# Optimization experiments

Hardware: AMD Instinct MI355X
Metric: run time of the kernel (lower is better)

The kernel has to match this reference:

```python
import math
import jax
import jax.numpy as jnp
from jax import lax

D_MODEL = 1024
BATCH = 8
SEQ = 2048
DEPTH = 2
DEC_BATCH = 128
DEC_SEQ = 4
PAST_LEN = 16384

HEAD_DIM = 64
N_MIXERS = 4
HEADS = D_MODEL // (N_MIXERS * HEAD_DIM)
RET_DK = HEAD_DIM
RET_DV = HEAD_DIM
GLA_DK = HEAD_DIM // 2
GLA_DV = HEAD_DIM
GLA_GATE_RANK = 16
GLA_GATE_NORM = 16.0
HG_DK = HEAD_DIM
HG_DV = HEAD_DIM
GDN_DK = HEAD_DIM
GDN_DV = HEAD_DIM
CONV_W = 4
GDN_CONV_CH = HEADS * (2 * GDN_DK + GDN_DV)
MIX_WIDTH = HEADS * (RET_DV + GLA_DV + HG_DV + GDN_DV)
D_FF = ((8 * D_MODEL // 3 + 127) // 128) * 128
CHUNK = 64
ROPE_BASE = 10000.0
LN_EPS = 1e-5
RMS_EPS = 1e-6
ALPHA = (2.0 * DEPTH) ** 0.25
DEEPNORM_BETA = (8.0 * DEPTH) ** -0.25
N_MOD = 9
MIX_COLS = (
    HEADS * RET_DK, HEADS * RET_DK, HEADS * RET_DV, HEADS * RET_DV,
    HEADS * GLA_DK, HEADS * GLA_DK, HEADS * GLA_DV, GLA_GATE_RANK, HEADS * GLA_DV,
    HEADS * HG_DK, HEADS * HG_DK, HEADS * HG_DV, HEADS * HG_DV,
    GDN_CONV_CH, HEADS, HEADS, HEADS * GDN_DV,
)
IN_COLS = sum(MIX_COLS)


def _layer_norm(x, g, b):
    xf = x.astype(jnp.float32)
    mu = jnp.mean(xf, axis=-1, keepdims=True)
    var = jnp.mean(jnp.square(xf - mu), axis=-1, keepdims=True)
    y = (xf - mu) * lax.rsqrt(var + LN_EPS)
    return (y * g.astype(jnp.float32) + b.astype(jnp.float32)).astype(x.dtype)


def _rms(x, g=None):
    xf = x.astype(jnp.float32)
    y = xf * lax.rsqrt(jnp.mean(jnp.square(xf), axis=-1, keepdims=True) + RMS_EPS)
    return y if g is None else y * g.astype(jnp.float32)


def _l2norm(x):
    xf = x.astype(jnp.float32)
    return xf * lax.rsqrt(jnp.sum(jnp.square(xf), axis=-1, keepdims=True) + RMS_EPS)


def _rotary(x, pos):
    half = x.shape[-1] // 2
    inv = ROPE_BASE ** (-jnp.arange(half, dtype=jnp.float32) / half)
    ang = pos[:, None] * inv[None, :]
    cos = jnp.cos(ang)[None, :, None, :]
    sin = jnp.sin(ang)[None, :, None, :]
    x1, x2 = x[..., :half], x[..., half:]
    return jnp.concatenate([x1 * cos - x2 * sin, x1 * sin + x2 * cos], axis=-1)


def _swiglu(h, wi, wo):
    a, b = jnp.split(h @ wi, 2, axis=-1)
    return (jax.nn.silu(a) * b) @ wo


def _split_cols(t):
    out, start = [], 0
    for w in MIX_COLS:
        out.append(t[..., start:start + w])
        start += w
    return out


def _chunking(T):
    c = min(CHUNK, T)
    return c, -(-T // c) * c


def _prep(t, tp, c):
    t = jnp.swapaxes(t, 1, 2).astype(jnp.float32)
    b, h, T, d = t.shape
    t = jnp.pad(t, ((0, 0), (0, 0), (0, tp - T), (0, 0)))
    return jnp.moveaxis(t.reshape(b, h, tp // c, c, d), 2, 0)


def _unchunk(o, T):
    nc, b, h, c, d = o.shape
    o = jnp.moveaxis(o, 0, 2).reshape(b, h, nc * c, d)[:, :, :T]
    return jnp.swapaxes(o, 1, 2)


def _gla_scan(q, k, v, g, s0):
    T = q.shape[1]
    c, tp = _chunking(T)
    xs = tuple(_prep(t, tp, c) for t in (q, k, v, g))
    causal = jnp.tril(jnp.ones((c, c), dtype=bool))[:, :, None]

    def step(S, inp):
        qc, kc, vc, gc = inp
        G = jnp.cumsum(gc, axis=2)
        diff = G[:, :, :, None, :] - G[:, :, None, :, :]
        decay = jnp.where(causal, jnp.exp(jnp.where(causal, diff, 0.0)), 0.0)
        att = jnp.einsum('bhtd,bhsd,bhtsd->bhts', qc, kc, decay)
        o = att @ vc + (qc * jnp.exp(G)) @ S
        gl = G[:, :, -1:, :]
        S = jnp.exp(gl[:, :, 0, :, None]) * S + jnp.einsum('bhsd,bhsv->bhdv', kc * jnp.exp(gl - G), vc)
        return S, o

    s, o = lax.scan(step, s0.astype(jnp.float32), xs)
    return _unchunk(o, T), s.astype(s0.dtype)


def _gdn_scan(q, k, v, beta, g, s0):
    T = q.shape[1]
    c, tp = _chunking(T)
    xs = tuple(_prep(t, tp, c) for t in (q, k, v, beta[..., None], g[..., None]))
    incl = jnp.tril(jnp.ones((c, c), dtype=bool))
    strict = jnp.tril(jnp.ones((c, c), dtype=bool), -1)
    eye = jnp.eye(c, dtype=jnp.float32)

    def step(S, inp):
        qc, kc, vc, bc, gc = inp
        G = jnp.cumsum(gc, axis=2)
        diff = G - jnp.swapaxes(G, -1, -2)
        L = jnp.where(incl, jnp.exp(jnp.where(incl, diff, 0.0)), 0.0)
        a = jnp.where(strict, bc * (kc @ jnp.swapaxes(kc, -1, -2)) * L, 0.0)
        tm = eye + a
        u = lax.linalg.triangular_solve(tm, bc * vc, left_side=True, lower=True, unit_diagonal=True)
        w = lax.linalg.triangular_solve(tm, bc * jnp.exp(G) * kc, left_side=True, lower=True, unit_diagonal=True)
        delta = u - w @ S
        o = ((qc @ jnp.swapaxes(kc, -1, -2)) * L) @ delta + (qc * jnp.exp(G)) @ S
        gl = G[:, :, -1:, :]
        S = jnp.exp(gl) * S + jnp.swapaxes(kc * jnp.exp(gl - G), -1, -2) @ delta
        return S, o

    s, o = lax.scan(step, s0.astype(jnp.float32), xs)
    return _unchunk(o, T), s.astype(s0.dtype)


def _causal_conv(u, buf, w):
    T = u.shape[1]
    up = jnp.concatenate([buf.astype(u.dtype), u], axis=1)
    out = sum(up[:, i:i + T] * w[i] for i in range(CONV_W))
    return out, up[:, -(CONV_W - 1):].astype(buf.dtype)


def _token_mixing(h, pos, lb_l, st, l, p):
    B, T, _ = h.shape
    f32 = jnp.float32
    ret_s, gla_s, hg_s, gdn_s, conv_s = st
    (rq, rk, rv, rg, aq, ak, av, alr, ag, hq, hf, hi, hg, dqkv, db, da, dg) = _split_cols(h @ p['w_in'][l])
    heads = lambda t: t.reshape(B, T, HEADS, -1)

    q = _rotary(heads(rq).astype(f32), pos)
    k = _rotary(heads(rk).astype(f32), pos) * RET_DK ** -0.5
    ret_decay = jnp.log(1.0 - 2.0 ** (-5.0 - jnp.arange(HEADS, dtype=f32)))
    g = jnp.broadcast_to(ret_decay[:, None], (B, T, HEADS, RET_DK))
    o_ret, ret_s = _gla_scan(q, k, heads(rv), g, ret_s)
    o_ret = _rms(o_ret) * jax.nn.silu(heads(rg).astype(f32))

    gk = jax.nn.log_sigmoid((alr @ p['gla_wg'][l] + p['gla_bg'][l]).astype(f32)) / GLA_GATE_NORM
    o_gla, gla_s = _gla_scan(heads(aq).astype(f32) * GLA_DK ** -0.5, heads(ak), heads(av), heads(gk), gla_s)
    o_gla = _rms(o_gla, p['gla_norm'][l]) * jax.nn.silu(heads(ag).astype(f32))

    zf = heads(hf.astype(f32))
    lbh = lb_l.reshape(HEADS, HG_DK)
    log_f = jnp.log(lbh + (1.0 - lbh) * jax.nn.sigmoid(zf))
    k_h = (1.0 - lbh) * jax.nn.sigmoid(-zf)
    q_h = jax.nn.silu(heads(hq).astype(f32)) * HG_DK ** -0.5
    o_hg, hg_s = _gla_scan(q_h, k_h, heads(hi), log_f, hg_s)
    o_hg = _rms(o_hg, p['hg_norm'][l]) * jax.nn.silu(heads(hg).astype(f32))

    u, conv_s = _causal_conv(dqkv, conv_s, p['gdn_conv'][l])
    u = jax.nn.silu(u)
    uq, uk, uv = jnp.split(u, [HEADS * GDN_DK, 2 * HEADS * GDN_DK], axis=-1)
    q_d = _l2norm(heads(uq)) * GDN_DK ** -0.5
    k_d = _l2norm(heads(uk))
    beta = jax.nn.sigmoid(db.astype(f32))
    g_d = -jnp.exp(p['gdn_a_log'][l].astype(f32)) * jax.nn.softplus(da.astype(f32) + p['gdn_dt_bias'][l].astype(f32))
    o_gdn, gdn_s = _gdn_scan(q_d, k_d, heads(uv), beta, g_d, gdn_s)
    o_gdn = _rms(o_gdn, p['gdn_norm'][l]) * jax.nn.silu(heads(dg).astype(f32))

    o = jnp.concatenate([t.reshape(B, T, -1) for t in (o_ret, o_gla, o_hg, o_gdn)], axis=-1).astype(h.dtype)
    return o @ p['w_out'][l], (ret_s, gla_s, hg_s, gdn_s, conv_s)


def _layer(x, c, pos, l, st, p, lb):
    mod = jax.nn.silu(c) @ p['ada_w'][l] + p['ada_b'][l]
    sh1, sc1, gt1, sh2, sc2, gt2, sh3, sc3, gt3 = jnp.split(mod[:, None, :], N_MOD, axis=-1)
    h = x * (1.0 + sc1) + sh1
    x = _layer_norm(ALPHA * x + 0.5 * (1.0 + gt1) * _swiglu(h, p['ffn1_wi'][l], p['ffn1_wo'][l]),
                    p['ln_g'][l, 0], p['ln_b'][l, 0])
    h = x * (1.0 + sc2) + sh2
    m, new_st = _token_mixing(h, pos, lb[l], st, l, p)
    x = _layer_norm(ALPHA * x + (1.0 + gt2) * m, p['ln_g'][l, 1], p['ln_b'][l, 1])
    h = x * (1.0 + sc3) + sh3
    x = _layer_norm(ALPHA * x + 0.5 * (1.0 + gt3) * _swiglu(h, p['ffn2_wi'][l], p['ffn2_wo'][l]),
                    p['ln_g'][l, 2], p['ln_b'][l, 2])
    return x, new_st


def _trunk(x, c, pos, states, p, lb):
    new = []
    for l in range(DEPTH):
        x, st = _layer(x, c, pos, l, tuple(s[l] for s in states), p, lb)
        new.append(st)
    return x, tuple(jnp.stack([n[i] for n in new]) for i in range(len(states)))


def setup_inputs(seed: int = 0) -> dict:
    key = jax.random.key(seed)
    ks = jax.random.split(key, 32)
    f32 = jnp.float32
    d = D_MODEL

    def nrm(k, shape, s):
        return jax.random.normal(k, shape, f32) * s

    u_a = jax.random.uniform(ks[26], (DEPTH, HEADS), f32, 1.0, 16.0)
    u_dt = jax.random.uniform(ks[27], (DEPTH, HEADS), f32)
    dt = jnp.exp(u_dt * (math.log(0.1) - math.log(0.001)) + math.log(0.001))
    return {
        'x_prompt': nrm(ks[0], (BATCH, SEQ, d), 1.0),
        'x_sample': nrm(ks[1], (DEC_BATCH, DEC_SEQ, d), 1.0),
        'state_ret': nrm(ks[2], (DEPTH, DEC_BATCH, HEADS, RET_DK, RET_DV), 0.5),
        'state_gla': nrm(ks[3], (DEPTH, DEC_BATCH, HEADS, GLA_DK, GLA_DV), 0.5),
        'state_hgrn': nrm(ks[4], (DEPTH, DEC_BATCH, HEADS, HG_DK, HG_DV), 0.5),
        'state_gdn': nrm(ks[5], (DEPTH, DEC_BATCH, HEADS, GDN_DK, GDN_DV), 0.5),
        'state_gdn_conv': nrm(ks[6], (DEPTH, DEC_BATCH, CONV_W - 1, GDN_CONV_CH), 1.0),
        'c_prompt': nrm(ks[7], (BATCH, d), 1.0),
        'c_sample': nrm(ks[8], (DEC_BATCH, d), 1.0),
        'ada_w': nrm(ks[9], (DEPTH, d, N_MOD * d), 0.1 * d ** -0.5),
        'ada_b': nrm(ks[10], (DEPTH, N_MOD * d), 0.02),
        'ln_g': 1.0 + nrm(ks[11], (DEPTH, 3, d), 0.02),
        'ln_b': nrm(ks[12], (DEPTH, 3, d), 0.02),
        'ffn1_wi': nrm(ks[13], (DEPTH, d, 2 * D_FF), d ** -0.5),
        'ffn1_wo': nrm(ks[14], (DEPTH, D_FF, d), D_FF ** -0.5 * DEEPNORM_BETA),
        'ffn2_wi': nrm(ks[15], (DEPTH, d, 2 * D_FF), d ** -0.5),
# ... rest of the reference not shown
```

## Files before the change

kernel.hip:

```cpp
#include <hip/hip_runtime.h>
#include <hip/hip_cooperative_groups.h>
#include <cstdio>
#include <cstdint>
namespace cg = cooperative_groups;
namespace pg8 {
#define PG8_LAS __attribute__((address_space(3)))
typedef unsigned short bf16_t;
typedef short bf16x8 __attribute__((ext_vector_type(8)));
typedef float f32x4 __attribute__((ext_vector_type(4)));
typedef unsigned u32x4 __attribute__((ext_vector_type(4)));
constexpr int BM = 256, BK = 64, HALF = 128, HTB = HALF * BK * 2  , STAGE_BYTES = 8 * HTB, NXCD = 8, WGM = 8;

__host__ __device__ __forceinline__ int lds_byte(int r, int c) { const int st = (r >> 4) * 2 + (c >> 5), rr = r & 15, cc = c & 31, ob = rr * 64 + cc * 2; return st * 1024 + (ob ^ (((ob >> 9) & 1) << 5)); }
__host__ __device__ __forceinline__ void stage_rc(int b, int& R, int& C) { const int st = b / 1024, sb = b % 1024, swz = sb ^ (((sb >> 9) & 1) << 5); R = (st >> 1) * 16 + swz / 64; C = (st & 1) * 32 + (swz % 64) / 2; }
__host__ __device__ __forceinline__ int perm32(int rho) { const int n = rho >> 4, i = rho & 15; return 8 * (i >> 2) + 4 * n + (i & 3); }

struct Unit { int pm, pn, k0, nt; };
struct Gemm { const bf16_t* A; const bf16_t* Bt; int M, N, K; };

struct StaticOrder {
    int nM, nN, nwg, G, c, ntf;
    __host__ __device__ void init(int M, int N, int G_, int c_, int K_ = 1024) { nM = M / BM; nN = N / BM; nwg = nM * nN; G = G_; c = c_; ntf = K_ / BK; }
    __host__ __device__ bool next(int i, Unit& u) const {
        const long L = (long)i * G + c; if (L >= nwg) return false;
// ... 291 lines not shown
    XcdBarrier b; b.bar = bar; b.x = xb_xcc_id(); b.st = st;
    if (threadIdx.x == 0) (void)xb_add(&bar[XB_XCNT(b.x)], 1u);
    return b;
}
__device__ __forceinline__ void xcd_barrier_complete(unsigned* bar, unsigned x, unsigned& nloc, unsigned& nx) {
    const unsigned G = gridDim.x * gridDim.y * gridDim.z;
    unsigned sum, cnt, mine, sp = 0u;
    for (;;) {
        sum = 0u; cnt = 0u; mine = 0u;
#pragma unroll
        for (unsigned j = 0; j < 16; ++j) { const unsigned c = xb_ld(&bar[XB_XCNT(j)]); sum += c; cnt += (c > 0u) ? 1u : 0u; mine = (j == x) ? c : mine; }
        if (sum == G) break;
        __builtin_amdgcn_s_sleep(1);
        if ((++sp & 255u) == 0u) { if (xb_ld(&bar[XB_TMO])) break; if (sp > XB_SPIN_CAP) { atomicAdd(&bar[XB_TMO], 1u); break; } }
    }
    nloc = mine > 0u ? mine : 1u; nx = cnt > 0u ? cnt : 1u;
}

__device__ __forceinline__ void xcd_barrier(const XcdBarrier& b) {
    asm volatile("s_waitcnt vmcnt(0)" ::: "memory");
    __syncthreads();
    if (threadIdx.x == 0) {
        unsigned* bar = b.bar;
        __builtin_amdgcn_s_waitcnt(0);
        unsigned nloc = b.st[0], nx = b.st[1];
        if (nloc == 0u) { xcd_barrier_complete(bar, b.x, nloc, nx); b.st[0] = nloc; b.st[1] = nx; }
        const unsigned old = xb_add(&bar[XB_XSUB(b.x)], 1u);
        const unsigned gen = old / nloc;
        if (old + 1u == (gen + 1u) * nloc) {
            __builtin_amdgcn_fence(__ATOMIC_RELEASE, "agent");
            asm volatile("s_waitcnt vmcnt(0)" ::: "memory");
            const unsigned og = xb_add(&bar[XB_TOP], 1u);
            const unsigned tg = og / nx;
            if (og + 1u == (tg + 1u) * nx) xb_add(&bar[XB_TOPGEN], 1u);
            else XB_SPIN(xb_ld(&bar[XB_TOPGEN]) == tg, bar);
            __builtin_amdgcn_fence(__ATOMIC_ACQUIRE, "agent");
            xb_add(&bar[XB_XGEN(b.x)], 1u);
            asm volatile("s_waitcnt vmcnt(0)" ::: "memory");
        } else {
            XB_SPIN(xb_ld(&bar[XB_XGEN(b.x)]) == gen, bar);
            __builtin_amdgcn_fence(__ATOMIC_ACQUIRE, "agent");
            asm volatile("s_waitcnt vmcnt(0)" ::: "memory");
        }
    }
    __syncthreads();
}

constexpr int MISC_OFF = LDS_BYTES - 256;
__device__ __forceinline__ void grid_bar(const Args& args, LAS unsigned char* lds) {
    XcdBarrier b; b.bar = (unsigned*)fresh_ptr(args.ws); b.x = xb_xcc_id(); b.st = (volatile LAS unsigned*)(lds + MISC_OFF);
    xcd_barrier(b);
}

namespace pg8 {
struct EpiSwiglu {
    static constexpr bool PERM = true, AFTER_DRAIN = false;
    bf16_t* O; int ldc;
    __device__ __forceinline__ void operator()(const f32x4 (&acc)[2][2][4][2], const Unit& u, int wr, int wc, int fr, int fq) const {
        const int row0 = u.pm * BM + wr * 64 + fr, col0 = u.pn * 128 + wc * 32 + 8 * fq;
#pragma unroll
        for (int ai = 0; ai < 2; ++ai)
#pragma unroll
            for (int m = 0; m < 4; ++m) {
                bf16_t* rowp = O + (size_t)(row0 + ai * HALF + m * 16) * ldc + col0;
                float h[8];
#pragma unroll
                for (int n = 0; n < 2; ++n)
#pragma unroll
                    for (int j = 0; j < 4; ++j) {
                        const float a = acc[ai][0][m][n][j], b = acc[ai][1][m][n][j];
                        const float e = __builtin_amdgcn_exp2f(-1.44269504f * a);
                        h[n * 4 + j] = a * __builtin_amdgcn_rcpf(1.0f + e) * b;
                    }
                u32x4 w; w.x = cvt_pk_bf16(h[0], h[1]); w.y = cvt_pk_bf16(h[2], h[3]); w.z = cvt_pk_bf16(h[4], h[5]); w.w = cvt_pk_bf16(h[6], h[7]);
                *(u32x4*)rowp = w;
            }
    }
};
struct EpiPlain {
    static constexpr bool PERM = true, AFTER_DRAIN = false;
    bf16_t* O; int ldc;
    __device__ __forceinline__ void operator()(const f32x4 (&acc)[2][2][4][2], const Unit& u, int wr, int wc, int fr, int fq) const {
        const int row0 = u.pm * BM + wr * 64 + fr, col0 = u.pn * BM + wc * 32 + 8 * fq;
#pragma unroll
        for (int ai = 0; ai < 2; ++ai)
#pragma unroll
            for (int m = 0; m < 4; ++m) {
                bf16_t* rowp = O + (size_t)(row0 + ai * HALF + m * 16) * ldc + col0;
#pragma unroll
                for (int bj = 0; bj < 2; ++bj) { const f32x4 v0 = acc[ai][bj][m][0], v1 = acc[ai][bj][m][1];
                    u32x4 w; w.x = cvt_pk_bf16(v0[0], v0[1]); w.y = cvt_pk_bf16(v0[2], v0[3]); w.z = cvt_pk_bf16(v1[0], v1[1]); w.w = cvt_pk_bf16(v1[2], v1[3]);
                    *(u32x4*)(rowp + bj * HALF) = w; }
            }
    }
};
struct EpiRes {
    static constexpr bool PERM = false, AFTER_DRAIN = false;
    float* X; float* PART; const float* gate; float scale; int ntf;
    __device__ __forceinline__ void operator()(const f32x4 (&acc)[2][2][4][2], const Unit& u, int wr, int wc, int fr, int fq) const {
        const int col0 = u.pn * BM + wc * 32 + 4 * fq;
        const bool full = (u.nt == ntf);
        float* pbase = PART + (size_t)(u.k0 / SplitOrder::PK) * (512 * 1024);
#pragma unroll
        for (int ai = 0; ai < 2; ++ai)
#pragma unroll
            for (int m = 0; m < 4; ++m) {
                const int r = u.pm * BM + ai * HALF + wr * 64 + m * 16 + fr;
                const int bi = r < 16384 ? (r >> 11) : 8 + ((r - 16384) >> 2);
                const float* gp = gate + (size_t)bi * 9216;
                float* xo = full ? X + (size_t)r * 1024 : pbase + (size_t)(r - 16384) * 1024;
#pragma unroll
                for (int bj = 0; bj < 2; ++bj)
#pragma unroll
                    for (int n = 0; n < 2; ++n) {
                        const int c = col0 + bj * HALF + n * 16;
                        const f32x4 gv = *(const f32x4*)(gp + c);
                        f32x4 o = (gv * scale + scale) * acc[ai][bj][m][n];
                        if (full) o += *(const f32x4*)(xo + c);
                        *(f32x4*)(xo + c) = o;
                    }
                asm volatile("" ::: "memory");
            }
    }
};
struct EpiMod {
    static constexpr bool PERM = false, AFTER_DRAIN = false;
    float* MODp; const float* ada_b;
    __device__ __forceinline__ void operator()(const f32x4 (&acc)[2][2][4][2], const Unit& u, int wr, int wc, int fr, int fq) const {
        const int col0 = u.pn * BM + wc * 32 + 4 * fq;
        const int l = (u.pn * BM) / 9216;
#pragma unroll
        for (int ai = 0; ai < 2; ++ai)
#pragma unroll
            for (int m = 0; m < 4; ++m) {
                const int r = u.pm * BM + ai * HALF + wr * 64 + m * 16 + fr;
                if (r < 136) {
#pragma unroll
                    for (int bj = 0; bj < 2; ++bj)
#pragma unroll
                        for (int n = 0; n < 2; ++n) {
                            const int c = col0 + bj * HALF + n * 16;
                            const f32x4 o = acc[ai][bj][m][n] + *(const f32x4*)(ada_b + c);
                            *(f32x4*)(MODp + (size_t)(l * 136 + r) * 9216 + (c - l * 9216)) = o;
                        }
                }
            }
    }
};
}

__device__ __forceinline__ void transpose_item(const float* W, int K, int N, bf16* WT, int dest_row0, LAS float* scr, int k0, int n0, int lane) {
    const int nn = n0 + (lane & 31); const bool ok = nn < N;
#pragma unroll 8
    for (int i = 0; i < 32; ++i) { const int kk = 2 * i + (lane >> 5); scr[kk * 33 + (lane & 31)] = ok ? W[(size_t)(k0 + kk) * N + nn] : 0.f; }
    LDS_WAIT();
    const int c = lane & 7;
#pragma unroll
    for (int j = 0; j < 4; ++j) { const int n = (lane >> 3) + 8 * j; const LAS float* s = scr + (8 * c) * 33 + n;
        v4u o; o.x = pk2(s[0 * 33], s[1 * 33]); o.y = pk2(s[2 * 33], s[3 * 33]); o.z = pk2(s[4 * 33], s[5 * 33]); o.w = pk2(s[6 * 33], s[7 * 33]);
        *(v4u*)(WT + (size_t)(dest_row0 + n) * K + k0 + 8 * c) = o; }
    LDS_WAIT();
}

__device__ __forceinline__ void p0_prologue(const Args& args, LAS unsigned char* lds_) {
    const Ctx C = make_ctx(args, lds_);
    LAS float* scr = (LAS float*)(C.lds + C.wave * 16384);
    constexpr int I_WI = 16 * 176, I_WO = 44 * 32, I_WIN = 16 * 121, I_WOUT = 16 * 32, I_ADA = 16 * 288;
    constexpr int I_LAYER = 2 * I_WI + 2 * I_WO + I_WIN + I_WOUT + I_ADA;
    for (int it = C.gw; it < 2 * I_LAYER; it += C.NGW) {
        const int l = it / I_LAYER; int r = it - l * I_LAYER;
        unsigned char* wl = C.ws + WS_W + (size_t)l * W_LAYER;
        if (r < 2 * (I_WI + I_WO)) {
            const int f = r / (I_WI + I_WO); r -= f * (I_WI + I_WO);
            if (r < I_WI) {
                const int kb = r / 176, nb = r % 176, n0 = nb * 32;
                const int half = n0 / DFF, j = n0 - half * DFF, t = j >> 7, jj = j & 127;
                transpose_item((f ? args.in[15] : args.in[13]) + (size_t)l * D * NWI, D, NWI, (bf16*)(wl + (f ? W_WI2 : W_WI1)), 256 * t + 128 * half + jj, scr, kb * 64, n0, C.lane);
            } else { r -= I_WI;
                const int kb = r / 32, nb = r % 32;
                transpose_item((f ? args.in[16] : args.in[14]) + (size_t)l * DFF * D, DFF, D, (bf16*)(wl + (f ? W_WO2 : W_WO1)), nb * 32, scr, kb * 64, nb * 32, C.lane);
            }
            continue;
        }
        r -= 2 * (I_WI + I_WO);
        if (r < I_WIN) { const int kb = r / 121, nb = r % 121;
            transpose_item(args.in[17] + (size_t)l * D * NIN, D, NIN, (bf16*)(wl + W_WIN), nb * 32, scr, kb * 64, nb * 32, C.lane); continue; }
        r -= I_WIN;
        if (r < I_WOUT) { const int kb = r / 32, nb = r % 32;
            transpose_item(args.in[27] + (size_t)l * D * D, D, D, (bf16*)(wl + W_WOUT), nb * 32, scr, kb * 64, nb * 32, C.lane); continue; }
        r -= I_WOUT;
        { const int kb = r / 288, nb = r % 288;
            transpose_item(args.in[9] + (size_t)l * D * NMODC, D, NMODC, (bf16*)(C.ws + WS_BIG), l * NMODC + nb * 32, scr, kb * 64, nb * 32, C.lane); }
    }
    const int gt = C.gw * 64 + C.lane, NGT = C.NGW * 64;
    for (int i = gt; i < 2 * 224 * 128; i += NGT) { const int l = i / (224 * 128), rr = (i / 128) % 224, ch = i & 127;
        *(v4u*)(C.ws + WS_W + (size_t)l * W_LAYER + W_WIN + ((size_t)(3872 + rr) * 1024 + ch * 8) * 2) = (v4u){0u, 0u, 0u, 0u}; }
    for (int i = gt; i < 256 * 256; i += NGT) { const int row = i >> 8, c4 = (i & 255) * 4;
        v2u o = (v2u){0u, 0u};
        if (row < NB) { const float* src = row < BP ? args.in[7] + (size_t)row * D : args.in[8] + (size_t)(row - BP) * D; const f32x4 v = *(const f32x4*)(src + c4);
            o.x = pk2(siluf_(v.x), siluf_(v.y)); o.y = pk2(siluf_(v.z), siluf_(v.w)); }
        *(v2u*)(C.ws + WS_AC + ((size_t)row * D + c4) * 2) = o; }
    for (int i = gt; i < 2052 * 32; i += NGT) { const int p = i >> 5, j = i & 31; const double pos = p < 2048 ? (double)p : (double)(16384 + (p - 2048));
        double inv = 1.0; for (int q = 0; q < j; ++q) inv *= 0.7498942093324559;
        const double ang = pos * inv; const double n = rint(ang * 0.15915494309189535);
        const float rr = (float)((ang - n * 6.283185307179586) - n * 2.4492935982947064e-16);
        ((f32x2*)(C.ws + WS_ROPE))[i] = (f32x2){__cosf(rr), __sinf(rr)}; }
}

__device__ __forceinline__ void p2_modulate0(const Args& args, LAS unsigned char* lds_) {
    const Ctx C = make_ctx(args, lds_);
    const float* MOD = (const float*)(C.ws + WS_MOD); bf16* H = (bf16*)(C.ws + WS_H);
    for (int r = C.gw; r < M; r += C.NGW) {
        const float* xr = r < MP ? args.in[0] + (size_t)r * D : args.in[1] + (size_t)(r - MP) * D;
        const float* modr = MOD + (size_t)batch_of_row(r) * NMODC;
#pragma unroll
        for (int j = 0; j < 4; ++j) { const int c = (C.lane + 64 * j) * 4;
            const f32x4 v = *(const f32x4*)(xr + c), sh = *(const f32x4*)(modr + c), sc = *(const f32x4*)(modr + 1024 + c);
            const f32x4 h = v * (sc + 1.0f) + sh;
            *(f32x4*)(C.out + (size_t)r * D + c) = v * ALPHA;
            *(v2u*)(H + (size_t)r * D + c) = (v2u){pk2(h.x, h.y), pk2(h.z, h.w)}; }
    }
}

__device__ __forceinline__ void ln_phase(const Args& args, LAS unsigned char* lds_, int l, int which, bool write_h, int hl, int shc, int npart, float xscale) {
    const Ctx C = make_ctx(args, lds_);
    const float* MOD = (const float*)(C.ws + WS_MOD); bf16* H = (bf16*)(C.ws + WS_H);
    const float* g = args.in[11] + (size_t)(l * 3 + which) * D; const float* b = args.in[12] + (size_t)(l * 3 + which) * D;
    for (int r = C.gw; r < M; r += C.NGW) {
        float* xr = C.out + (size_t)r * D;
        f32x4 v[4]; float s = 0.f;
#pragma unroll
        for (int j = 0; j < 4; ++j) v[j] = *(const f32x4*)(xr + (C.lane + 64 * j) * 4);
        if (r >= MP) { const float* pp = (const float*)(C.ws + WS_SB) + (size_t)(r - MP) * D;
#pragma unroll 1
            for (int p = 0; p < npart; ++p, pp += 512 * 1024) {
#pragma unroll
                for (int j = 0; j < 4; ++j) v[j] += *(const f32x4*)(pp + (C.lane + 64 * j) * 4); } }
#pragma unroll
        for (int j = 0; j < 4; ++j) s += (v[j].x + v[j].y) + (v[j].z + v[j].w);
        const float mean = wave_sum(s) * (1.f / D); float s2 = 0.f;
#pragma unroll
        for (int j = 0; j < 4; ++j) { v[j] = v[j] - mean; s2 += (v[j].x * v[j].x + v[j].y * v[j].y) + (v[j].z * v[j].z + v[j].w * v[j].w); }
        const float rstd = 1.f / sqrtf(wave_sum(s2) * (1.f / D) + LN_EPS);
        const float* modr = MOD + (size_t)(hl * NB + batch_of_row(r)) * NMODC + shc * 1024;
#pragma unroll
        for (int j = 0; j < 4; ++j) { const int c = (C.lane + 64 * j) * 4;
            const f32x4 xn = v[j] * rstd * *(const f32x4*)(g + c) + *(const f32x4*)(b + c);
            *(f32x4*)(xr + c) = xn * xscale;
            if (write_h) { const f32x4 sh = *(const f32x4*)(modr + c), sc = *(const f32x4*)(modr + 1024 + c); const f32x4 h = xn * (sc + 1.0f) + sh;
                *(v2u*)(H + (size_t)r * D + c) = (v2u){pk2(h.x, h.y), pk2(h.z, h.w)}; }
        }
    }
}

struct PrepRaw { unsigned short rq1[4], rq2[4], rk1[4], rk2[4], aq[2], hf[4], hq[4], dx[12], db, da; v4u alr0, alr1; };
__device__ __forceinline__ void prep_load(PrepRaw& x, const bf16* P, int lane) {
    const int j = lane & 31;
#pragma unroll
    for (int h = 0; h < 4; ++h) { x.rq1[h] = P[C_RQ + h * 64 + j]; x.rq2[h] = P[C_RQ + h * 64 + 32 + j]; x.rk1[h] = P[C_RK + h * 64 + j]; x.rk2[h] = P[C_RK + h * 64 + 32 + j]; }
    x.alr0 = *(const v4u*)(P + C_ALR); x.alr1 = *(const v4u*)(P + C_ALR + 8);
#pragma unroll
    for (int i = 0; i < 2; ++i) x.aq[i] = P[C_AQ + lane + 64 * i];
#pragma unroll
    for (int i = 0; i < 4; ++i) { x.hf[i] = P[C_HF + lane + 64 * i]; x.hq[i] = P[C_HQ + lane + 64 * i]; }
#pragma unroll
    for (int i = 0; i < 12; ++i) x.dx[i] = P[C_DQKV + lane + 64 * i];
    x.db = P[C_DB + (lane & 3)]; x.da = P[C_DA + (lane & 3)];
}
__device__ __forceinline__ float wave_sum2(float v) { v = row16_sum(v); v += __shfl_xor(v, 16); v += __shfl_xor(v, 32); return v; }

__device__ __forceinline__ void prep_phase(const Args& args, LAS unsigned char* lds_, int l) {
    const Ctx C = make_ctx(args, lds_);
    const bf16* PROJ = (const bf16*)(C.ws + WS_BIG); bf16* SB = (bf16*)(C.ws + WS_SB); float* SF = (float*)(C.ws + WS_SF);
    const f32x2* ROPE = (const f32x2*)(C.ws + WS_ROPE);
    const int lane = C.lane;
    const float* wg = args.in[18] + (size_t)l * 16 * 128; const float* bg = args.in[19] + (size_t)l * 128;
    const float* cw = args.in[21] + (size_t)l * 4 * 768;
    constexpr int CH = 9;
    const int r0 = C.gw * CH, r1 = min(r0 + CH, M);
    if (r0 >= M) return;
    float lbv[4];
#pragma unroll
    for (int i = 0; i < 4; ++i) { lbv[i] = 0.f; if (l == 1) lbv[i] = 1.0f / (1.0f + expf(args.in[20][lane + 64 * i] - args.in[20][256 + lane + 64 * i])); }
    const float a_neg = -expf(args.in[22][l * 4 + (lane & 3)]), dtb = args.in[23][l * 4 + (lane & 3)];
    const float bg0 = bg[lane], bg1 = bg[lane + 64];
    float w1[12], w2[12], w3[12];
    auto load_window = [&](int r) {
        const bool isp = r < MP; const int rs = r - MP; const int b = isp ? (r >> 11) : (rs >> 2), t = isp ? (r & 2047) : (rs & 3);
        const float* cst = args.in[6] + ((size_t)(l * BS + b) * 3) * 768;
#pragma unroll
        for (int i = 0; i < 12; ++i) { const int ch = lane + 64 * i; const bf16* Pc = PROJ + (size_t)r * NINP + C_DQKV + ch;
            w1[i] = t >= 1 ? bf2f(Pc[-1 * NINP]) : (isp ? 0.f : cst[2 * 768 + ch]);
            w2[i] = t >= 2 ? bf2f(Pc[-2 * NINP]) : (isp ? 0.f : cst[(1 + t) * 768 + ch]);
            w3[i] = t >= 3 ? bf2f(Pc[-3 * NINP]) : (isp ? 0.f : cst[t * 768 + ch]); }
    };
    PrepRaw A; prep_load(A, PROJ + (size_t)r0 * NINP, lane);
    load_window(r0);
#pragma unroll 1
    for (int r = r0; r < r1; ++r) {
        PrepRaw B = A;
        if (r + 1 < r1) prep_load(B, PROJ + (size_t)(r + 1) * NINP, lane);
        int zo = 0; asm volatile("" : "+v"(zo));
        const bool isp = r < MP; const int rs = r - MP;
        const int b = isp ? (r >> 11) : (rs >> 2), t = isp ? (r & 2047) : (rs & 3);
        const int ridx = isp ? t : 2048 + t;
        bf16* sb = SB + (size_t)r * SBW; float* sf = SF + (size_t)r * SFW;
        { const int j = lane & 31; const bool hi = lane >= 32; const f32x2 cs = ROPE[ridx * 32 + j];
#pragma unroll
          for (int h = 0; h < 4; ++h) {
              const float q1 = bf2f(A.rq1[h]), q2 = bf2f(A.rq2[h]), k1 = bf2f(A.rk1[h]), k2 = bf2f(A.rk2[h]);
              const float qo = hi ? (q1 * cs.y + q2 * cs.x) : (q1 * cs.x - q2 * cs.y);
              const float ko = hi ? (k1 * cs.y + k2 * cs.x) : (k1 * cs.x - k2 * cs.y);
              sb[SB_RQ + h * 64 + lane] = (bf16)(pk2(qo, 0.f) & 0xffffu);
              sb[SB_RK + h * 64 + lane] = (bf16)(pk2(ko * 0.125f, 0.f) & 0xffffu);
          } }
        { const unsigned aw[8] = {A.alr0.x, A.alr0.y, A.alr0.z, A.alr0.w, A.alr1.x, A.alr1.y, A.alr1.z, A.alr1.w};
          float x0 = bg0, x1 = bg1;
#pragma unroll
          for (int i = 0; i < 8; ++i) { const float a0 = bflo(aw[i]), a1 = bfhi(aw[i]);
              x0 += a0 * wg[(2 * i) * 128 + lane + zo] + a1 * wg[(2 * i + 1) * 128 + lane + zo];
              x1 += a0 * wg[(2 * i) * 128 + lane + 64 + zo] + a1 * wg[(2 * i + 1) * 128 + lane + 64 + zo]; }
          const float sp0 = fmaxf(-x0, 0.f) + log1pf(expf(-fabsf(x0))), sp1 = fmaxf(-x1, 0.f) + log1pf(expf(-fabsf(x1)));
// ... 142 lines not shown
        const GAS bf16* sbr = (const GAS bf16*)(SB + (size_t)row0 * SBW); const GAS bf16* pr = (const GAS bf16*)(PROJ + (size_t)row0 * NINP); const GAS float* sfr = (const GAS float*)(SF + (size_t)row0 * SFW);
        const int vcol = slice * NV;
        if constexpr (KIND == 0) { qg = sbr + SB_RQ + h * 64; kg = sbr + SB_RK + h * 64; ks = SBW; vg = pr + C_RV + h * 64 + vcol; vs = NINP; fg = sfr; bg = sfr; }
        if constexpr (KIND == 1) { qg = sbr + SB_AQ + h * 32; kg = pr + C_AK + h * 32; ks = NINP; vg = pr + C_AV + h * 64 + vcol; vs = NINP; fg = sfr + SF_ADEC + h * 32; bg = sfr; }
        if constexpr (KIND == 2) { qg = sbr + SB_HQ + h * 64; kg = sbr; ks = SBW; vg = pr + C_HI + h * 64 + vcol; vs = NINP; fg = sfr + SF_HF + h * 64; bg = sfr; }
        if constexpr (KIND == 3) { qg = sbr + SB_DQ + h * 64; kg = sbr + SB_DK + h * 64; ks = SBW; vg = sbr + SB_DV + h * 64 + vcol; vs = SBW; fg = sfr; bg = sfr + SF_BETA + h; }
    }
    constexpr int QP = DK / 4;
    qg += (size_t)stok * SBW + spart * QP; kg += (size_t)stok * ks + spart * QP; fg += (size_t)stok * SFW + spart * QP;
    vg += (size_t)(lane & 15) * vs; bg += (size_t)(lane & 15) * SFW;
    GAS bf16* op = (GAS bf16*)(H + (size_t)row0 * D + KIND * 256 + h * 64 + slice * NV + rw * R);
    const float rdec = 1.0f - exp2f(-5.0f - (float)h);

    static_assert(R == 1, "scan_long: one column per lane row");
    f32x2 S2[DH / 2];
#pragma unroll
    for (int i = 0; i < DH / 2; ++i) S2[i] = (f32x2){0.f, 0.f};

    struct SR { v4u rq[QP / 8], rk[QP / 8]; f32x4 rf[QP / 4]; unsigned rv[NV / 2]; float rb0, rb1; };
    SR s0; s0.rb0 = s0.rb1 = 0.f;
    auto stage_load = [&](SR& sr, int c) {
        const size_t t = (size_t)c * CT;
#pragma unroll
        for (int i = 0; i < QP / 8; ++i) { sr.rq[i] = *(const GAS v4u*)(qg + t * SBW + i * 8); if constexpr (GK) sr.rk[i] = *(const GAS v4u*)(kg + t * ks + i * 8); }
        if constexpr (HASF) {
#pragma unroll
            for (int i = 0; i < QP / 4; ++i) sr.rf[i] = *(const GAS f32x4*)(fg + t * SFW + i * 4); }
        if (lane < 16) {
            if constexpr (NV == 4) { const v2u w = *(const GAS v2u*)(vg + t * vs); sr.rv[0] = w.x; sr.rv[1] = w.y; }
            if constexpr (NV == 8) { const v4u w = *(const GAS v4u*)(vg + t * vs); sr.rv[0] = w.x; sr.rv[1] = w.y; sr.rv[2] = w.z; sr.rv[3] = w.w; }
            if constexpr (NV == 16) { const v4u w = *(const GAS v4u*)(vg + t * vs), w2 = *(const GAS v4u*)(vg + t * vs + 8); sr.rv[0] = w.x; sr.rv[1] = w.y; sr.rv[2] = w.z; sr.rv[3] = w.w; sr.rv[4] = w2.x; sr.rv[5] = w2.y; sr.rv[6] = w2.z; sr.rv[7] = w2.w; }
            if constexpr (HASB) { sr.rb0 = bg[t * SFW]; sr.rb1 = bg[t * SFW + 4]; }
        }
    };
    auto stage_write = [&](SR& sr, int b) {
        LAS float* base = wl + b * BUF;
#pragma unroll
        for (int i = 0; i < QP / 8; ++i) {
            LAS float* qd = base + OQ + stok * DK + spart * QP + i * 8;
            *(LAS f32x4*)qd = (f32x4){bflo(sr.rq[i].x), bfhi(sr.rq[i].x), bflo(sr.rq[i].y), bfhi(sr.rq[i].y)}; *(LAS f32x4*)(qd + 4) = (f32x4){bflo(sr.rq[i].z), bfhi(sr.rq[i].z), bflo(sr.rq[i].w), bfhi(sr.rq[i].w)};
            if constexpr (GK) { LAS float* kd = base + OK_ + stok * DK + spart * QP + i * 8;
                *(LAS f32x4*)kd = (f32x4){bflo(sr.rk[i].x), bfhi(sr.rk[i].x), bflo(sr.rk[i].y), bfhi(sr.rk[i].y)}; *(LAS f32x4*)(kd + 4) = (f32x4){bflo(sr.rk[i].z), bfhi(sr.rk[i].z), bflo(sr.rk[i].w), bfhi(sr.rk[i].w)}; }
        }
        if constexpr (HASF) {
#pragma unroll
            for (int i = 0; i < QP / 4; ++i) { *(LAS f32x4*)(base + OF + stok * DK + spart * QP + i * 4) = sr.rf[i];
                if constexpr (KIND == 2) *(LAS f32x4*)(base + OK_ + stok * DK + spart * QP + i * 4) = 1.0f - sr.rf[i]; } }
        if (lane < 16) {
#pragma unroll
            for (int i = 0; i < NV / 2; ++i) { base[OV + lane * NV + 2 * i] = bflo(sr.rv[i]); base[OV + lane * NV + 2 * i + 1] = bfhi(sr.rv[i]); }
            if constexpr (HASB) { base[OB + lane * 2] = sr.rb0; base[OB + lane * 2 + 1] = sr.rb1; }
        }
    };
    static_assert(2 * BUF * 4 <= 32768, "per-wave LDS");
    const int nch = T / CT;
    struct Opnd { f32x2 q2[DH / 2], k2[DH / 2], f2[DH / 2]; float v; f32x2 bd; };
    auto ldop = [&](Opnd& x, const LAS float* base, int u) {
#pragma unroll
        for (int i = 0; i < DH / 4; ++i) { const f32x4 w = *(const LAS f32x4*)(base + OQ + u * DK + d0 + 4 * i); x.q2[2 * i] = (f32x2){w.x, w.y}; x.q2[2 * i + 1] = (f32x2){w.z, w.w}; }
#pragma unroll
        for (int i = 0; i < DH / 4; ++i) { const f32x4 w = *(const LAS f32x4*)(base + OK_ + u * DK + d0 + 4 * i); x.k2[2 * i] = (f32x2){w.x, w.y}; x.k2[2 * i + 1] = (f32x2){w.z, w.w}; }
        if constexpr (HASF) {
#pragma unroll
            for (int i = 0; i < DH / 4; ++i) { const f32x4 w = *(const LAS f32x4*)(base + OF + u * DK + d0 + 4 * i); x.f2[2 * i] = (f32x2){w.x, w.y}; x.f2[2 * i + 1] = (f32x2){w.z, w.w}; } }
        x.v = base[OV + u * NV + rw];
        if constexpr (HASB) x.bd = *(const LAS f32x2*)(base + OB + u * 2);
    };
    auto compute = [&](int c, const LAS float* base) {
#pragma unroll 1
        for (int ub = 0; ub < CT; ub += UNR) {
        float okeep[R];
#pragma unroll
        for (int vv = 0; vv < R; ++vv) okeep[vv] = 0.f;
        Opnd X; X.bd = (f32x2){0.f, 0.f};
#pragma unroll
        for (int i = 0; i < DH / 2; ++i) X.f2[i] = (f32x2){0.f, 0.f};
        ldop(X, base, ub);
#pragma unroll
        for (int uu_ = 0; uu_ < UNR; ++uu_) { const int u = ub + uu_;
            Opnd Y = X;
            if (uu_ + 1 < UNR) ldop(Y, base, u + 1);
            f32x2 (&q2)[DH / 2] = X.q2; f32x2 (&k2)[DH / 2] = X.k2; f32x2 (&f2)[DH / 2] = X.f2; const float vv_ = X.v; const f32x2 bd = X.bd;
            float o[1];
            if constexpr (KIND == 3) {
                f32x2 a = k2[0] * S2[0];
#pragma unroll
                for (int i = 1; i < DH / 2; ++i) a = __builtin_elementwise_fma(k2[i], S2[i], a);
                const float ks_ = row8_sum(a.x + a.y) * bd.y;
                const float uu = bd.x * (vv_ - ks_);
                const f32x2 de2 = (f32x2){bd.y, bd.y}, uu2 = (f32x2){uu, uu};
#pragma unroll
                for (int i = 0; i < DH / 2; ++i) S2[i] = __builtin_elementwise_fma(S2[i], de2, k2[i] * uu2);
            } else {
                const f32x2 v2 = (f32x2){vv_, vv_};
#pragma unroll
                for (int i = 0; i < DH / 2; ++i) {
                    f32x2 dec2;
                    if constexpr (KIND == 0) dec2 = (f32x2){rdec, rdec}; else dec2 = f2[i];
                    S2[i] = __builtin_elementwise_fma(S2[i], dec2, k2[i] * v2);
                }
            }
            { f32x2 a = q2[0] * S2[0];
#pragma unroll
              for (int i = 1; i < DH / 2; ++i) a = __builtin_elementwise_fma(q2[i], S2[i], a);
              o[0] = row8_sum(a.x + a.y); }
#pragma unroll
            for (int vv = 0; vv < R; ++vv) okeep[vv] = (dl == uu_) ? o[vv] : okeep[vv];
            X = Y;
        }
        {
            GAS bf16* o_ = op + (size_t)(c * CT + ub + dl) * D;
            if constexpr (R == 1) *o_ = (bf16)(pk2(okeep[0], 0.f) & 0xffffu);
            if constexpr (R == 2) *(GAS unsigned*)o_ = pk2(okeep[0], okeep[1]);
            if constexpr (R == 4) *(GAS v2u*)o_ = (v2u){pk2(okeep[0], okeep[1]), pk2(okeep[2], okeep[3])};
        }
        }
    };
    stage_load(s0, 0); stage_write(s0, 0);
#pragma unroll 1
    for (int c = 0; c < nch; c += 2) {
        stage_load(s0, min(c + 1, nch - 1));
        compute(c, wl);
        stage_write(s0, 1);
        stage_load(s0, min(c + 2, nch - 1));
        compute(c + 1, wl + BUF);
        stage_write(s0, 0);
    }
    const int v0 = slice * NV + rw * R;
#pragma unroll
    for (int i = 0; i < DH / 2; ++i) { sout[(size_t)(d0 + 2 * i) * 64 + v0] = S2[i].x; sout[(size_t)(d0 + 2 * i + 1) * 64 + v0] = S2[i].y; }
}

__device__ __forceinline__ void scan_phase(const Args& args, LAS unsigned char* lds_, int l, int mode = 0) {
    const Ctx C = make_ctx(args, lds_);
    constexpr int NLONG = 1024, NSHORT = BS * 144;
    const int slot = C.wave * 256 + (int)blockIdx.x;
    const int nidle = C.NGW - NLONG;
    for (int it = 0;; ++it) {
        int kind, b, h, slice, row0, T; bool isp;
        if (slot < NLONG) { if (it > 0 || mode == 2) break; isp = true; T = TP;
            const int kk_ = slot >> 8, i = slot & 255; kind = kk_ == 0 ? 3 : (kk_ == 1 ? 0 : (kk_ == 2 ? 2 : 1));
            { const int stream = (i & 7) | ((i >> 6) << 3); slice = (i >> 3) & 7; b = stream >> 2; h = stream & 3; }
            row0 = b * TP;
        } else { const int st = (slot - NLONG) + it * nidle; if (st >= NSHORT || mode == 1) break; isp = false; T = TS;
            b = st / 144; int i = st - b * 144;
            if (i < 64) { kind = 3; h = i >> 4; slice = i & 15; }
            else if (i < 96) { i -= 64; kind = 0; h = i >> 3; slice = i & 7; }
            else if (i < 128) { i -= 96; kind = 2; h = i >> 3; slice = i & 7; }
            else { i -= 128; kind = 1; h = i >> 2; slice = i & 3; }
            row0 = MP + b * TS;
        }
        const int nbat = isp ? BP : BS;
        const size_t sidx = (size_t)((l * nbat + b) * 4 + h);
        if (isp) {
            LAS float* wl = (LAS float*)(C.lds + C.wave * 32768);
            if (kind == 0) scan_long<0, 8, 1>(C, wl, row0, T, h, slice, C.out + O_PRET + sidx * 4096);
            else if (kind == 1) scan_long<1, 4, 1>(C, wl, row0, T, h, slice, C.out + O_PGLA + sidx * 2048);
            else if (kind == 2) scan_long<2, 8, 1>(C, wl, row0, T, h, slice, C.out + O_PHG + sidx * 4096);
            else scan_long<3, 8, 1>(C, wl, row0, T, h, slice, C.out + O_PGDN + sidx * 4096);
        } else {
            if (kind == 0) { scan_task<0, 4, 2>(C, row0, T, h, slice, args.in[2] + sidx * 4096, C.out + O_SRET + sidx * 4096); }
            else if (kind == 1) { scan_task<1, 2, 4>(C, row0, T, h, slice, args.in[3] + sidx * 2048, C.out + O_SGLA + sidx * 2048); }
            else if (kind == 2) { scan_task<2, 4, 2>(C, row0, T, h, slice, args.in[4] + sidx * 4096, C.out + O_SHG + sidx * 4096); }
            else { scan_task<3, 4, 1>(C, row0, T, h, slice, args.in[5] + sidx * 4096, C.out + O_SGDN + sidx * 4096); }
        }
    }
}

__device__ __forceinline__ void post_phase(const Args& args, LAS unsigned char* lds_, int l) {
    const Ctx C = make_ctx(args, lds_);
    const bf16* PROJ = (const bf16*)(C.ws + WS_BIG); bf16* H = (bf16*)(C.ws + WS_H);
    const int lane = C.lane, mixer = lane >> 4, cc = (lane & 15) * 16;
    const int gbase = mixer == 0 ? C_RG : mixer == 1 ? C_AG : mixer == 2 ? C_HG : C_DG;
    const float* nw = mixer == 1 ? args.in[24] + l * 64 : mixer == 2 ? args.in[25] + l * 64 : args.in[26] + l * 64;
    float w[16];
#pragma unroll
    for (int i = 0; i < 16; ++i) w[i] = mixer == 0 ? 1.0f : nw[(cc + i) & 63];
    for (int r = C.gw; r < M; r += C.NGW) {
        bf16* hp = H + (size_t)r * D + lane * 16; const bf16* gp = PROJ + (size_t)r * NINP + gbase + cc;
        const v4u a0 = *(const v4u*)hp, a1 = *(const v4u*)(hp + 8);
        const v4u g0 = *(const v4u*)gp, g1 = *(const v4u*)(gp + 8);
        float y[16], g[16];
        const unsigned aw[8] = {a0.x, a0.y, a0.z, a0.w, a1.x, a1.y, a1.z, a1.w}, gw_[8] = {g0.x, g0.y, g0.z, g0.w, g1.x, g1.y, g1.z, g1.w};
        float ss = 0.f;
#pragma unroll
        for (int i = 0; i < 8; ++i) { y[2 * i] = bflo(aw[i]); y[2 * i + 1] = bfhi(aw[i]); g[2 * i] = bflo(gw_[i]); g[2 * i + 1] = bfhi(gw_[i]); ss += y[2 * i] * y[2 * i] + y[2 * i + 1] * y[2 * i + 1]; }
        ss = quad_sum(ss);
        const float rs = rsqrtf(ss * (1.0f / 64.0f) + RMS_EPS);
        unsigned ow[8];
#pragma unroll
        for (int i = 0; i < 8; ++i) ow[i] = pk2(y[2 * i] * rs * w[2 * i] * siluf_(g[2 * i]), y[2 * i + 1] * rs * w[2 * i + 1] * siluf_(g[2 * i + 1]));
        *(v4u*)hp = (v4u){ow[0], ow[1], ow[2], ow[3]}; *(v4u*)(hp + 8) = (v4u){ow[4], ow[5], ow[6], ow[7]};
    }
}

__global__ void __launch_bounds__(NWAVES * 64, 2) mega_fwd(Args args) {
    extern __shared__ __attribute__((aligned(16))) unsigned char lds[];
    cg::grid_group grid = cg::this_grid();
    LAS unsigned char* const LDSP = (LAS unsigned char*)lds;
    const int G = (int)gridDim.x, bx = (int)blockIdx.x;
    if (threadIdx.x < 64) ((LAS unsigned*)(LDSP + MISC_OFF))[threadIdx.x] = 0u;
    __syncthreads();
    (void)xcd_barrier_post((unsigned*)args.ws, (volatile LAS unsigned*)(LDSP + MISC_OFF));
#define FRESH() float* out_ = fresh_ptr(args.out); unsigned char* ws = fresh_ptr(args.ws); \
    float* MOD = (float*)(ws + WS_MOD); bf16* H = (bf16*)(ws + WS_H); bf16* BIG = (bf16*)(ws + WS_BIG); (void)MOD; (void)H; (void)BIG; (void)out_;

    p0_prologue(args, LDSP);
    grid.sync();
    {
        FRESH();
        pg8::Gemm g{(const bf16*)(ws + WS_AC), BIG, 256, 2 * NMODC, D}; pg8::StaticOrder S; S.init(256, 2 * NMODC, G, bx, D);
        pg8::EpiMod E{MOD, args.in[10]};
        pg8::gemm_phase<pg8::EpiMod, pg8::StaticOrder, PG8_ALIGN, PG8_SP2>(LDSP, g, S, E);
    }
    grid_bar(args, LDSP);
    p2_modulate0(args, LDSP);
    grid_bar(args, LDSP);
#pragma unroll 1
    for (int l = 0; l < 2; ++l) {
#pragma unroll 1
        for (int f = 0; f < 2; ++f) {
            if (f == 1) {
                {
                    FRESH();
                    pg8::Gemm g{H, (const bf16*)(ws + WS_W + (size_t)l * W_LAYER + W_WIN), M, NINP, D}; pg8::StaticOrder S; S.init(M, NINP, G, bx, D);
                    pg8::EpiPlain E{BIG, NINP};
                    pg8::gemm_phase<pg8::EpiPlain, pg8::StaticOrder, PG8_ALIGN, PG8_SP2>(LDSP, g, S, E);
                }
                grid_bar(args, LDSP);
                prep_phase(args, LDSP, l);
                grid_bar(args, LDSP);
                scan_phase(args, LDSP, l);
#ifdef PROBE_SCANMODE
                grid_bar(args, LDSP); scan_phase(args, LDSP, l, PROBE_SCANMODE);
// ... 57 lines not shown
```

Before: 2.909 ms.

## Defer layer-1 weight conversion into scan phase idle waves and prefetch rows

Moves the bf16 transpose-conversion of layer-1 main weights out of the prologue and into the layer-0 scan phase, run by waves 4+ that are otherwise idle, by shrinking per-wave scan LDS to make room for scratch. The transpose loads are batched into registers before the LDS stores. The LayerNorm and post-norm loops now prefetch the next row's data one iteration ahead, and the scan operand loader uses precomputed base pointers. Together these aim to shorten the prologue and hide memory latency, at the cost of more registers and less LDS per scan wave.

Result: faster. 2.800 ms (-3.7%).

```diff
diff --git a/kernel.hip b/kernel.hip
--- a/kernel.hip
+++ b/kernel.hip
@@ -367,6 +367,8 @@
     xcd_barrier(b);
 }
 
+__device__ __forceinline__ float wave_sum2(float v) { v = row16_sum(v); v += __shfl_xor(v, 16); v += __shfl_xor(v, 32); return v; }
+
 namespace pg8 {
 struct EpiSwiglu {
     static constexpr bool PERM = true, AFTER_DRAIN = false;
@@ -466,8 +468,11 @@
 
 __device__ __forceinline__ void transpose_item(const float* W, int K, int N, bf16* WT, int dest_row0, LAS float* scr, int k0, int n0, int lane) {
     const int nn = n0 + (lane & 31); const bool ok = nn < N;
-#pragma unroll 8
-    for (int i = 0; i < 32; ++i) { const int kk = 2 * i + (lane >> 5); scr[kk * 33 + (lane & 31)] = ok ? W[(size_t)(k0 + kk) * N + nn] : 0.f; }
+    float tv[32];
+#pragma unroll
+    for (int i = 0; i < 32; ++i) { const int kk = 2 * i + (lane >> 5); tv[i] = ok ? W[(size_t)(k0 + kk) * N + nn] : 0.f; }
+#pragma unroll
+    for (int i = 0; i < 32; ++i) { const int kk = 2 * i + (lane >> 5); scr[kk * 33 + (lane & 31)] = tv[i]; }
     LDS_WAIT();
     const int c = lane & 7;
 #pragma unroll
@@ -477,35 +482,39 @@
     LDS_WAIT();
 }
 
+constexpr int I_WI = 16 * 176, I_WO = 44 * 32, I_WIN = 16 * 121, I_WOUT = 16 * 32, I_ADA = 16 * 288;
+constexpr int I_MAIN = 2 * I_WI + 2 * I_WO + I_WIN + I_WOUT, I_LAYER = I_MAIN + I_ADA;
+__device__ __forceinline__ void convert_item(const Args& args, unsigned char* ws, int l, int r, LAS float* scr, int lane) {
+    unsigned char* wl = ws + WS_W + (size_t)l * W_LAYER;
+    if (r < 2 * (I_WI + I_WO)) {
+        const int f = r / (I_WI + I_WO); r -= f * (I_WI + I_WO);
+        if (r < I_WI) {
+            const int kb = r / 176, nb = r % 176, n0 = nb * 32;
+            const int half = n0 / DFF, j = n0 - half * DFF, t = j >> 7, jj = j & 127;
+            transpose_item((f ? args.in[15] : args.in[13]) + (size_t)l * D * NWI, D, NWI, (bf16*)(wl + (f ? W_WI2 : W_WI1)), 256 * t + 128 * half + jj, scr, kb * 64, n0, lane);
+        } else { r -= I_WI;
+            const int kb = r / 32, nb = r % 32;
+            transpose_item((f ? args.in[16] : args.in[14]) + (size_t)l * DFF * D, DFF, D, (bf16*)(wl + (f ? W_WO2 : W_WO1)), nb * 32, scr, kb * 64, nb * 32, lane);
+        }
+        return;
+    }
+    r -= 2 * (I_WI + I_WO);
+    if (r < I_WIN) { const int kb = r / 121, nb = r % 121;
+        transpose_item(args.in[17] + (size_t)l * D * NIN, D, NIN, (bf16*)(wl + W_WIN), nb * 32, scr, kb * 64, nb * 32, lane); return; }
+    r -= I_WIN;
+    if (r < I_WOUT) { const int kb = r / 32, nb = r % 32;
+        transpose_item(args.in[27] + (size_t)l * D * D, D, D, (bf16*)(wl + W_WOUT), nb * 32, scr, kb * 64, nb * 32, lane); return; }
+    r -= I_WOUT;
+    { const int kb = r / 288, nb = r % 288;
+        transpose_item(args.in[9] + (size_t)l * D * NMODC, D, NMODC, (bf16*)(ws + WS_BIG), l * NMODC + nb * 32, scr, kb * 64, nb * 32, lane); }
+}
+
 __device__ __forceinline__ void p0_prologue(const Args& args, LAS unsigned char* lds_) {
     const Ctx C = make_ctx(args, lds_);
     LAS float* scr = (LAS float*)(C.lds + C.wave * 16384);
-    constexpr int I_WI = 16 * 176, I_WO = 44 * 32, I_WIN = 16 * 121, I_WOUT = 16 * 32, I_ADA = 16 * 288;
-    constexpr int I_LAYER = 2 * I_WI + 2 * I_WO + I_WIN + I_WOUT + I_ADA;
-    for (int it = C.gw; it < 2 * I_LAYER; it += C.NGW) {
-        const int l = it / I_LAYER; int r = it - l * I_LAYER;
-        unsigned char* wl = C.ws + WS_W + (size_t)l * W_LAYER;
-        if (r < 2 * (I_WI + I_WO)) {
-            const int f = r / (I_WI + I_WO); r -= f * (I_WI + I_WO);
-            if (r < I_WI) {
-                const int kb = r / 176, nb = r % 176, n0 = nb * 32;
-                const int half = n0 / DFF, j = n0 - half * DFF, t = j >> 7, jj = j & 127;
-                transpose_item((f ? args.in[15] : args.in[13]) + (size_t)l * D * NWI, D, NWI, (bf16*)(wl + (f ? W_WI2 : W_WI1)), 256 * t + 128 * half + jj, scr, kb * 64, n0, C.lane);
-            } else { r -= I_WI;
-                const int kb = r / 32, nb = r % 32;
-                transpose_item((f ? args.in[16] : args.in[14]) + (size_t)l * DFF * D, DFF, D, (bf16*)(wl + (f ? W_WO2 : W_WO1)), nb * 32, scr, kb * 64, nb * 32, C.lane);
-            }
-            continue;
-        }
-        r -= 2 * (I_WI + I_WO);
-        if (r < I_WIN) { const int kb = r / 121, nb = r % 121;
-            transpose_item(args.in[17] + (size_t)l * D * NIN, D, NIN, (bf16*)(wl + W_WIN), nb * 32, scr, kb * 64, nb * 32, C.lane); continue; }
-        r -= I_WIN;
-        if (r < I_WOUT) { const int kb = r / 32, nb = r % 32;
-            transpose_item(args.in[27] + (size_t)l * D * D, D, D, (bf16*)(wl + W_WOUT), nb * 32, scr, kb * 64, nb * 32, C.lane); continue; }
-        r -= I_WOUT;
-        { const int kb = r / 288, nb = r % 288;
-            transpose_item(args.in[9] + (size_t)l * D * NMODC, D, NMODC, (bf16*)(C.ws + WS_BIG), l * NMODC + nb * 32, scr, kb * 64, nb * 32, C.lane); }
+    for (int it = C.gw; it < I_LAYER + I_ADA; it += C.NGW) {
+        if (it < I_LAYER) convert_item(args, C.ws, 0, it, scr, C.lane);
+        else convert_item(args, C.ws, 1, I_MAIN + (it - I_LAYER), scr, C.lane);
     }
     const int gt = C.gw * 64 + C.lane, NGT = C.NGW * 64;
     for (int i = gt; i < 2 * 224 * 128; i += NGT) { const int l = i / (224 * 128), rr = (i / 128) % 224, ch = i & 127;
@@ -541,11 +550,19 @@
     const Ctx C = make_ctx(args, lds_);
     const float* MOD = (const float*)(C.ws + WS_MOD); bf16* H = (bf16*)(C.ws + WS_H);
     const float* g = args.in[11] + (size_t)(l * 3 + which) * D; const float* b = args.in[12] + (size_t)(l * 3 + which) * D;
+    f32x4 nv[4];
+    if (C.gw < M) {
+#pragma unroll
+        for (int j = 0; j < 4; ++j) nv[j] = *(const f32x4*)(C.out + (size_t)C.gw * D + (C.lane + 64 * j) * 4); }
+#pragma unroll 1
     for (int r = C.gw; r < M; r += C.NGW) {
         float* xr = C.out + (size_t)r * D;
         f32x4 v[4]; float s = 0.f;
 #pragma unroll
-        for (int j = 0; j < 4; ++j) v[j] = *(const f32x4*)(xr + (C.lane + 64 * j) * 4);
+        for (int j = 0; j < 4; ++j) v[j] = nv[j];
+        if (r + C.NGW < M) {
+#pragma unroll
+            for (int j = 0; j < 4; ++j) nv[j] = *(const f32x4*)(xr + (size_t)C.NGW * D + (C.lane + 64 * j) * 4); }
         if (r >= MP) { const float* pp = (const float*)(C.ws + WS_SB) + (size_t)(r - MP) * D;
 #pragma unroll 1
             for (int p = 0; p < npart; ++p, pp += 512 * 1024) {
@@ -553,10 +570,10 @@
                 for (int j = 0; j < 4; ++j) v[j] += *(const f32x4*)(pp + (C.lane + 64 * j) * 4); } }
 #pragma unroll
         for (int j = 0; j < 4; ++j) s += (v[j].x + v[j].y) + (v[j].z + v[j].w);
-        const float mean = wave_sum(s) * (1.f / D); float s2 = 0.f;
+        const float mean = wave_sum2(s) * (1.f / D); float s2 = 0.f;
 #pragma unroll
         for (int j = 0; j < 4; ++j) { v[j] = v[j] - mean; s2 += (v[j].x * v[j].x + v[j].y * v[j].y) + (v[j].z * v[j].z + v[j].w * v[j].w); }
-        const float rstd = 1.f / sqrtf(wave_sum(s2) * (1.f / D) + LN_EPS);
+        const float rstd = 1.f / sqrtf(wave_sum2(s2) * (1.f / D) + LN_EPS);
         const float* modr = MOD + (size_t)(hl * NB + batch_of_row(r)) * NMODC + shc * 1024;
 #pragma unroll
         for (int j = 0; j < 4; ++j) { const int c = (C.lane + 64 * j) * 4;
@@ -582,7 +599,6 @@
     for (int i = 0; i < 12; ++i) x.dx[i] = P[C_DQKV + lane + 64 * i];
     x.db = P[C_DB + (lane & 3)]; x.da = P[C_DA + (lane & 3)];
 }
-__device__ __forceinline__ float wave_sum2(float v) { v = row16_sum(v); v += __shfl_xor(v, 16); v += __shfl_xor(v, 32); return v; }
 
 __device__ __forceinline__ void prep_phase(const Args& args, LAS unsigned char* lds_, int l) {
     const Ctx C = make_ctx(args, lds_);
@@ -831,19 +847,19 @@
             if constexpr (HASB) { base[OB + lane * 2] = sr.rb0; base[OB + lane * 2 + 1] = sr.rb1; }
         }
     };
-    static_assert(2 * BUF * 4 <= 32768, "per-wave LDS");
+    static_assert(2 * BUF * 4 <= 26624, "per-wave LDS");
     const int nch = T / CT;
     struct Opnd { f32x2 q2[DH / 2], k2[DH / 2], f2[DH / 2]; float v; f32x2 bd; };
-    auto ldop = [&](Opnd& x, const LAS float* base, int u) {
-#pragma unroll
-        for (int i = 0; i < DH / 4; ++i) { const f32x4 w = *(const LAS f32x4*)(base + OQ + u * DK + d0 + 4 * i); x.q2[2 * i] = (f32x2){w.x, w.y}; x.q2[2 * i + 1] = (f32x2){w.z, w.w}; }
-#pragma unroll
-        for (int i = 0; i < DH / 4; ++i) { const f32x4 w = *(const LAS f32x4*)(base + OK_ + u * DK + d0 + 4 * i); x.k2[2 * i] = (f32x2){w.x, w.y}; x.k2[2 * i + 1] = (f32x2){w.z, w.w}; }
+    auto ldop = [&](Opnd& x, const LAS float* bq, const LAS float* bv, const LAS float* bb, int uu) {
+#pragma unroll
+        for (int i = 0; i < DH / 4; ++i) { const f32x4 w = *(const LAS f32x4*)(bq + OQ + uu * DK + 4 * i); x.q2[2 * i] = (f32x2){w.x, w.y}; x.q2[2 * i + 1] = (f32x2){w.z, w.w}; }
+#pragma unroll
+        for (int i = 0; i < DH / 4; ++i) { const f32x4 w = *(const LAS f32x4*)(bq + OK_ + uu * DK + 4 * i); x.k2[2 * i] = (f32x2){w.x, w.y}; x.k2[2 * i + 1] = (f32x2){w.z, w.w}; }
         if constexpr (HASF) {
 #pragma unroll
-            for (int i = 0; i < DH / 4; ++i) { const f32x4 w = *(const LAS f32x4*)(base + OF + u * DK + d0 + 4 * i); x.f2[2 * i] = (f32x2){w.x, w.y}; x.f2[2 * i + 1] = (f32x2){w.z, w.w}; } }
-        x.v = base[OV + u * NV + rw];
-        if constexpr (HASB) x.bd = *(const LAS f32x2*)(base + OB + u * 2);
+            for (int i = 0; i < DH / 4; ++i) { const f32x4 w = *(const LAS f32x4*)(bq + OF + uu * DK + 4 * i); x.f2[2 * i] = (f32x2){w.x, w.y}; x.f2[2 * i + 1] = (f32x2){w.z, w.w}; } }
+        x.v = bv[uu * NV];
+        if constexpr (HASB) x.bd = *(const LAS f32x2*)(bb + uu * 2);
     };
     auto compute = [&](int c, const LAS float* base) {
 #pragma unroll 1
@@ -854,11 +870,12 @@
         Opnd X; X.bd = (f32x2){0.f, 0.f};
 #pragma unroll
         for (int i = 0; i < DH / 2; ++i) X.f2[i] = (f32x2){0.f, 0.f};
-        ldop(X, base, ub);
+        const LAS float* bq = base + ub * DK + d0; const LAS float* bv = base + OV + ub * NV + rw; const LAS float* bb = base + OB + ub * 2;
+        ldop(X, bq, bv, bb, 0);
 #pragma unroll
         for (int uu_ = 0; uu_ < UNR; ++uu_) { const int u = ub + uu_;
             Opnd Y = X;
-            if (uu_ + 1 < UNR) ldop(Y, base, u + 1);
+            if (uu_ + 1 < UNR) ldop(Y, bq, bv, bb, uu_ + 1);
             f32x2 (&q2)[DH / 2] = X.q2; f32x2 (&k2)[DH / 2] = X.k2; f32x2 (&f2)[DH / 2] = X.f2; const float vv_ = X.v; const f32x2 bd = X.bd;
             float o[1];
             if constexpr (KIND == 3) {
@@ -932,7 +949,7 @@
         const int nbat = isp ? BP : BS;
         const size_t sidx = (size_t)((l * nbat + b) * 4 + h);
         if (isp) {
-            LAS float* wl = (LAS float*)(C.lds + C.wave * 32768);
+            LAS float* wl = (LAS float*)(C.lds + C.wave * 26624);
             if (kind == 0) scan_long<0, 8, 1>(C, wl, row0, T, h, slice, C.out + O_PRET + sidx * 4096);
             else if (kind == 1) scan_long<1, 4, 1>(C, wl, row0, T, h, slice, C.out + O_PGLA + sidx * 2048);
             else if (kind == 2) scan_long<2, 8, 1>(C, wl, row0, T, h, slice, C.out + O_PHG + sidx * 4096);
@@ -944,6 +961,10 @@
             else { scan_task<3, 4, 1>(C, row0, T, h, slice, args.in[5] + sidx * 4096, C.out + O_SGDN + sidx * 4096); }
         }
     }
+    if (l == 0 && C.wave >= 4 && mode != 1) {
+        LAS float* scr = (LAS float*)(C.lds + 4 * 26624 + (C.wave - 4) * 8704);
+        for (int it = (C.wave - 4) * 256 + (int)blockIdx.x; it < I_MAIN; it += 1024) convert_item(args, C.ws, 1, it, scr, C.lane);
+    }
 }
 
 __device__ __forceinline__ void post_phase(const Args& args, LAS unsigned char* lds_, int l) {
@@ -955,10 +976,15 @@
     float w[16];
 #pragma unroll
     for (int i = 0; i < 16; ++i) w[i] = mixer == 0 ? 1.0f : nw[(cc + i) & 63];
+    v4u na0, na1, ng0, ng1;
+    if (C.gw < M) { const bf16* hp = H + (size_t)C.gw * D + lane * 16; const bf16* gp = PROJ + (size_t)C.gw * NINP + gbase + cc;
+        na0 = *(const v4u*)hp; na1 = *(const v4u*)(hp + 8); ng0 = *(const v4u*)gp; ng1 = *(const v4u*)(gp + 8); }
+#pragma unroll 1
     for (int r = C.gw; r < M; r += C.NGW) {
         bf16* hp = H + (size_t)r * D + lane * 16; const bf16* gp = PROJ + (size_t)r * NINP + gbase + cc;
-        const v4u a0 = *(const v4u*)hp, a1 = *(const v4u*)(hp + 8);
-        const v4u g0 = *(const v4u*)gp, g1 = *(const v4u*)(gp + 8);
+        const v4u a0 = na0, a1 = na1, g0 = ng0, g1 = ng1;
+        if (r + C.NGW < M) { const bf16* hn = hp + (size_t)C.NGW * D; const bf16* gn = gp + (size_t)C.NGW * NINP;
+            na0 = *(const v4u*)hn; na1 = *(const v4u*)(hn + 8); ng0 = *(const v4u*)gn; ng1 = *(const v4u*)(gn + 8); }
         float y[16], g[16];
         const unsigned aw[8] = {a0.x, a0.y, a0.z, a0.w, a1.x, a1.y, a1.z, a1.w}, gw_[8] = {g0.x, g0.y, g0.z, g0.w, g1.x, g1.y, g1.z, g1.w};
         float ss = 0.f;
```
